# Kernel tuning notes

Hardware: AMD Instinct MI355X
Metric: run time of the kernel (lower is better)

The kernel has to match this reference:

```python
"""Hybrid YOCO-style decoder trunk: gated linear attention (GLA) self-decoder layer(s), then multi-head latent attention (MLA) cross-decoder layer(s) that all read ONE shared compressed K/V built from the residual stream after the last GLA layer.

Every layer: [half-step SwiGLU] -> [token mixer] -> [half-step SwiGLU] (Conformer macaron). Every sub-layer uses sandwich RMSNorm plus adaLN shift/scale/gate from a per-sequence conditioning vector c.
Inputs: x (BATCH, SEQ, D_MODEL) float32, c (BATCH, D_MODEL) float32, positions (BATCH, SEQ) int32, plus parameters.
Output: (BATCH, SEQ, D_MODEL).
"""
import jax, jax.numpy as jnp
from jax import lax

D_MODEL = 1024
BATCH = 8
SEQ = 4096
DEPTH = 2

N_A_LAYERS = DEPTH // 2
N_B_LAYERS = DEPTH - N_A_LAYERS
N_SUBLAYERS = 3
GLA_HEADS = 4
GLA_DK = D_MODEL // 2 // GLA_HEADS
GLA_DV = D_MODEL // GLA_HEADS
GLA_GATE_RANK = 16
GLA_TAU = 16.0
GLA_CHUNK = 64
MLA_HEADS = 8
QK_NOPE = 128
QK_ROPE = 64
V_HEAD = 128
KV_LORA = 256
Q_LORA = 384
ROPE_THETA = 10000.0
Q_BLOCK = 128
D_FF = 2816
EPS = 1e-6
MAX_POS_OFFSET = 1024


def rmsnorm(x, g):
    xf = x.astype(jnp.float32)
    y = xf * lax.rsqrt(jnp.mean(xf * xf, axis=-1, keepdims=True) + EPS)
    return (y * g.astype(jnp.float32)).astype(x.dtype)


def swiglu(h, w_gu, w_down):
    gate, up = jnp.split(h @ w_gu, 2, axis=-1)
    return (jax.nn.silu(gate) * up) @ w_down


def sublayer(x, shift, scale, gate, g_pre, g_post, fn, res_weight):
    h = rmsnorm(x, g_pre) * (1 + scale[:, None, :]) + shift[:, None, :]
    return x + res_weight * gate[:, None, :] * rmsnorm(fn(h), g_post)


def rope_tables(positions):
    inv_freq = ROPE_THETA ** (-jnp.arange(0, QK_ROPE, 2, dtype=jnp.float32) / QK_ROPE)
    ang = positions.astype(jnp.float32)[..., None] * inv_freq
    return jnp.cos(ang), jnp.sin(ang)


def apply_rope(x, cos, sin):
    cos = cos.astype(x.dtype)
    sin = sin.astype(x.dtype)
    x1, x2 = jnp.split(x, 2, axis=-1)
    return jnp.concatenate([x1 * cos - x2 * sin, x1 * sin + x2 * cos], axis=-1)


def gla_chunked(q, k, v, log_a):
    '''Causal gated linear attention, S_t = diag(a_t) S_{t-1} + k_t^T v_t, o_t = q_t S_t.
    q, k, log_a: (B, S, H, DK); v: (B, S, H, DV). Chunkwise: intra-chunk quadratic, inter-chunk state scan.'''
    B, S, H, DK = q.shape
    C = GLA_CHUNK
    N = S // C
    f32 = jnp.float32

    def chunks(t):
        return t.astype(f32).reshape(B, N, C, H, t.shape[-1]).transpose(0, 3, 1, 2, 4)

    q, k, v, log_a = chunks(q) * DK ** -0.5, chunks(k), chunks(v), chunks(log_a)
    b = jnp.cumsum(log_a, axis=3)
    b_last = b[:, :, :, -1:, :]
    q_dec = q * jnp.exp(b)
    k_dec = k * jnp.exp(-b)
    causal = jnp.tril(jnp.ones((C, C), dtype=bool))
    att = jnp.where(causal, jnp.einsum('bhnid,bhnjd->bhnij', q_dec, k_dec), 0.0)
    o_intra = jnp.einsum('bhnij,bhnjv->bhniv', att, v)
    upd = jnp.einsum('bhncd,bhncv->bhndv', k * jnp.exp(b_last - b), v)
    decay = jnp.exp(b_last[:, :, :, 0, :])

    def step(state, inp):
        dec, u = inp
        return dec[..., None] * state + u, state

    s0 = jnp.zeros((B, H, DK, v.shape[-1]), f32)
    _, states = lax.scan(step, s0, (jnp.moveaxis(decay, 2, 0), jnp.moveaxis(upd, 2, 0)))
    states = jnp.moveaxis(states, 0, 2)
    o = o_intra + jnp.einsum('bhncd,bhndv->bhncv', q_dec, states)
    return o.transpose(0, 2, 3, 1, 4).reshape(B, S, H, v.shape[-1])


def gla_mixer(h, w_in, w_gate_up, b_gate, g_out, w_out):
    B, S, _ = h.shape
    kd = GLA_HEADS * GLA_DK
    vd = GLA_HEADS * GLA_DV
    q, k, v, g_low, r = jnp.split(h @ w_in, [kd, 2 * kd, 2 * kd + vd, 2 * kd + vd + GLA_GATE_RANK], axis=-1)
    log_a = jax.nn.log_sigmoid((g_low @ w_gate_up + b_gate).astype(jnp.float32)) / GLA_TAU
    o = gla_chunked(q.reshape(B, S, GLA_HEADS, GLA_DK), k.reshape(B, S, GLA_HEADS, GLA_DK),
                    v.reshape(B, S, GLA_HEADS, GLA_DV), log_a.reshape(B, S, GLA_HEADS, GLA_DK))
    o = rmsnorm(o, g_out).astype(h.dtype).reshape(B, S, vd)
    return (o * jax.nn.silu(r)) @ w_out


def mla_shared_kv(h, w_kv_a, g_kv, w_kv_b, cos, sin):
    '''Shared key/value side of MLA: compressed latent, per-head keys/values, decoupled rotary key.'''
    B, S, _ = h.shape
    c_kv, k_pe = jnp.split(h @ w_kv_a, [KV_LORA], axis=-1)
    c_kv = rmsnorm(c_kv, g_kv)
    k_rope = apply_rope(k_pe, cos, sin)
    kv = (c_kv @ w_kv_b).reshape(B, S, MLA_HEADS, QK_NOPE + V_HEAD)
    k_nope, v = jnp.split(kv, [QK_NOPE], axis=-1)
    return k_nope, k_rope, v


def mla_mixer(h, k_nope, k_rope, v, w_dq, g_q, w_uq, w_out, cos, sin):
    B, S, _ = h.shape
    c_q = rmsnorm(h @ w_dq, g_q)
    q = (c_q @ w_uq).reshape(B, S, MLA_HEADS, QK_NOPE + QK_ROPE)
    q_nope, q_rope = jnp.split(q, [QK_NOPE], axis=-1)
    q_rope = apply_rope(q_rope, cos[:, :, None, :], sin[:, :, None, :])
    scale = (QK_NOPE + QK_ROPE) ** -0.5
    nb = S // Q_BLOCK
    qn_blocks = q_nope.reshape(B, nb, Q_BLOCK, MLA_HEADS, QK_NOPE).transpose(1, 0, 2, 3, 4)
    qr_blocks = q_rope.reshape(B, nb, Q_BLOCK, MLA_HEADS, QK_ROPE).transpose(1, 0, 2, 3, 4)
    key_pos = jnp.arange(S)
    neg = jnp.finfo(jnp.float32).min

    def attend(args):
        qn, qr, blk = args
        s = (jnp.einsum('bqhd,bkhd->bhqk', qn, k_nope) +
             jnp.einsum('bqhr,bkr->bhqk', qr, k_rope)).astype(jnp.float32) * scale
        q_pos = blk * Q_BLOCK + jnp.arange(Q_BLOCK)
        s = jnp.where(key_pos[None, :] <= q_pos[:, None], s, neg)
        p = jax.nn.softmax(s, axis=-1).astype(v.dtype)
        return jnp.einsum('bhqk,bkhv->bqhv', p, v)

    o = lax.map(attend, (qn_blocks, qr_blocks, jnp.arange(nb)))
    o = o.transpose(1, 0, 2, 3, 4).reshape(B, S, MLA_HEADS * V_HEAD)
    return o @ w_out


def setup_inputs(seed: int = 0) -> dict:
    key = jax.random.key(seed)
    ks = jax.random.split(key, 24)
    D = D_MODEL
    f32 = jnp.float32

    def w(k, shape, fan_in):
        return jax.random.normal(k, shape, f32) * fan_in ** -0.5

    def gain(k, shape):
        return 1.0 + 0.1 * jax.random.normal(k, shape, f32)

    def bias(k, shape):
        return 0.01 * jax.random.normal(k, shape, f32)

    gla_in_cols = 2 * GLA_HEADS * GLA_DK + 2 * GLA_HEADS * GLA_DV + GLA_GATE_RANK
    offsets = jax.random.randint(ks[2], (BATCH, 1), 0, MAX_POS_OFFSET, dtype=jnp.int32)
    return {
        'x': jax.random.normal(ks[0], (BATCH, SEQ, D), f32),
        'c': jax.random.normal(ks[1], (BATCH, D), f32),
        'positions': offsets + jnp.arange(SEQ, dtype=jnp.int32)[None, :],
        'cond_w': w(ks[3], (DEPTH, D, 3 * N_SUBLAYERS * D), D),
        'cond_b': bias(ks[4], (DEPTH, 3 * N_SUBLAYERS * D)),
        'norm_g': gain(ks[5], (DEPTH, N_SUBLAYERS, 2, D)),
        'ffn_w_gu': w(ks[6], (DEPTH, 2, D, 2 * D_FF), D),
        'ffn_w_down': w(ks[7], (DEPTH, 2, D_FF, D), D_FF),
        'gla_w_in': w(ks[8], (N_A_LAYERS, D, gla_in_cols), D),
        'gla_w_gate_up': w(ks[9], (N_A_LAYERS, GLA_GATE_RANK, GLA_HEADS * GLA_DK), GLA_GATE_RANK),
        'gla_b_gate': 0.1 * jax.random.normal(ks[10], (N_A_LAYERS, GLA_HEADS * GLA_DK), f32),
        'gla_g_out': gain(ks[11], (N_A_LAYERS, GLA_DV)),
        'gla_w_out': w(ks[12], (N_A_LAYERS, GLA_HEADS * GLA_DV, D), GLA_HEADS * GLA_DV),
        'kv_g_in': gain(ks[13], (D,)),
        'kv_cond_w': w(ks[14], (D, 2 * D), D),
        'kv_cond_b': bias(ks[15], (2 * D,)),
        'mla_w_kv_a': w(ks[16], (D, KV_LORA + QK_ROPE), D),
        'mla_g_kv': gain(ks[17], (KV_LORA,)),
        'mla_w_kv_b': w(ks[18], (KV_LORA, MLA_HEADS * (QK_NOPE + V_HEAD)), KV_LORA),
        'mla_w_dq': w(ks[19], (N_B_LAYERS, D, Q_LORA), D),
        'mla_g_q': gain(ks[20], (N_B_LAYERS, Q_LORA)),
        'mla_w_uq': w(ks[21], (N_B_LAYERS, Q_LORA, MLA_HEADS * (QK_NOPE + QK_ROPE)), Q_LORA),
        'mla_w_out': w(ks[22], (N_B_LAYERS, MLA_HEADS * V_HEAD, D), MLA_HEADS * V_HEAD),
    }


def reference(x, c, positions, cond_w, cond_b, norm_g, ffn_w_gu, ffn_w_down,
              gla_w_in, gla_w_gate_up, gla_b_gate, gla_g_out, gla_w_out,
              kv_g_in, kv_cond_w, kv_cond_b, mla_w_kv_a, mla_g_kv, mla_w_kv_b,
              mla_w_dq, mla_g_q, mla_w_uq, mla_w_out):
    cos, sin = rope_tables(positions)
    c_act = jax.nn.silu(c)
    k_nope = k_rope = v_shared = None
    for layer in range(DEPTH):
        mods = jnp.split(c_act @ cond_w[layer] + cond_b[layer], 3 * N_SUBLAYERS, axis=-1)
        g = norm_g[layer]
        x = sublayer(x, mods[0], mods[1], mods[2], g[0, 0], g[0, 1],
                     lambda h: swiglu(h, ffn_w_gu[layer, 0], ffn_w_down[layer, 0]), 0.5)
        if layer < N_A_LAYERS:
            i = layer
            x = sublayer(x, mods[3], mods[4], mods[5], g[1, 0], g[1, 1],
                         lambda h: gla_mixer(h, gla_w_in[i], gla_w_gate_up[i], gla_b_gate[i],
                                             gla_g_out[i], gla_w_out[i]), 1.0)
        else:
            i = layer - N_A_LAYERS
            x = sublayer(x, mods[3], mods[4], mods[5], g[1, 0], g[1, 1],
                         lambda h: mla_mixer(h, k_nope, k_rope, v_shared, mla_w_dq[i], mla_g_q[i],
                                             mla_w_uq[i], mla_w_out[i], cos, sin), 1.0)
        x = sublayer(x, mods[6], mods[7], mods[8], g[2, 0], g[2, 1],
                     lambda h: swiglu(h, ffn_w_gu[layer, 1], ffn_w_down[layer, 1]), 0.5)
        if layer == N_A_LAYERS - 1:
            kv_shift, kv_scale = jnp.split(c_act @ kv_cond_w + kv_cond_b, 2, axis=-1)
            h_kv = rmsnorm(x, kv_g_in) * (1 + kv_scale[:, None, :]) + kv_shift[:, None, :]
            k_nope, k_rope, v_shared = mla_shared_kv(h_kv, mla_w_kv_a, mla_g_kv, mla_w_kv_b, cos, sin)
    return x
```

## Files before the change

### kernel.hip

```cpp
#include <hip/hip_runtime.h>
#include <hip/hip_cooperative_groups.h>
#include <cstdio>
namespace cg = cooperative_groups;

#define LAS __attribute__((address_space(3)))
#define DI __device__ __forceinline__
typedef unsigned short bf16_t;
typedef short bf16x8 __attribute__((ext_vector_type(8)));
typedef float f32x2 __attribute__((ext_vector_type(2)));
typedef float f32x4 __attribute__((ext_vector_type(4)));
typedef float f32x16 __attribute__((ext_vector_type(16)));
typedef unsigned u32x2 __attribute__((ext_vector_type(2)));
typedef unsigned u32x4 __attribute__((ext_vector_type(4)));
typedef __bf16 bf16v2 __attribute__((ext_vector_type(2)));

#ifndef MULTI_LAUNCH
#define MULTI_LAUNCH 0
#endif
#ifndef DUP_MASK
#define DUP_MASK 0u
#endif

constexpr int T = 32768, D = 1024, SEQ = 4096, NB = 8, DFF = 2816;
constexpr int NTHREADS = 512;
// ... 82 lines not shown
#pragma unroll
        for (int ai = 0; ai < 2; ++ai)
#pragma unroll
            for (int m = 0; m < 4; ++m) { float* rowp = C + (size_t)(row0 + ai * HALF + m * 16) * ldc + col0;
#pragma unroll
                for (int bj = 0; bj < 2; ++bj)
#pragma unroll
                    for (int n = 0; n < 2; ++n) *(f32x4*)(rowp + bj * HALF + n * 16) = acc[ai][bj][m][n]; }
    }
};
struct EpiBf16 {
    static constexpr bool PERM = true;
    bf16_t* O; int ldc; float* glow; int glow_pn;
    DI void operator()(const f32x4 (&acc)[2][2][4][2], const Unit& u, int wr, int wc, int fr, int fq) const {
        const int row0 = u.pm * BM + wr * 64 + fr, col0 = u.pn * BM + wc * 32 + 8 * fq;
        const bool gl = (glow != nullptr) && (u.pn == glow_pn) && (wc == 0) && (fq < 2);
#pragma unroll
        for (int ai = 0; ai < 2; ++ai)
#pragma unroll
            for (int m = 0; m < 4; ++m) { const int row = row0 + ai * HALF + m * 16; bf16_t* rowp = O + (size_t)row * ldc + col0;
#pragma unroll
                for (int bj = 0; bj < 2; ++bj) { const f32x4 v0 = acc[ai][bj][m][0], v1 = acc[ai][bj][m][1];
                    u32x4 pk; pk[0] = pk2(v0[0], v0[1]); pk[1] = pk2(v0[2], v0[3]); pk[2] = pk2(v1[0], v1[1]); pk[3] = pk2(v1[2], v1[3]);
                    *(u32x4*)(rowp + bj * HALF) = pk;
                    if (bj == 0 && gl) { *(f32x4*)(glow + (size_t)row * 16 + 8 * fq) = v0; *(f32x4*)(glow + (size_t)row * 16 + 8 * fq + 4) = v1; } } }
    }
};
struct EpiSwiglu {
    static constexpr bool PERM = true;
    bf16_t* O;
    DI void operator()(const f32x4 (&acc)[2][2][4][2], const Unit& u, int wr, int wc, int fr, int fq) const {
        const int row0 = u.pm * BM + wr * 64 + fr, col0 = u.pn * HALF + wc * 32 + 8 * fq;
#pragma unroll
        for (int ai = 0; ai < 2; ++ai)
#pragma unroll
            for (int m = 0; m < 4; ++m) { bf16_t* rowp = O + (size_t)(row0 + ai * HALF + m * 16) * DFF + col0;
                const f32x4 g0 = acc[ai][0][m][0], g1 = acc[ai][0][m][1], u0 = acc[ai][1][m][0], u1 = acc[ai][1][m][1];
                u32x4 pk;
                pk[0] = pk2(silu_f(g0[0]) * u0[0], silu_f(g0[1]) * u0[1]); pk[1] = pk2(silu_f(g0[2]) * u0[2], silu_f(g0[3]) * u0[3]);
                pk[2] = pk2(silu_f(g1[0]) * u1[0], silu_f(g1[1]) * u1[1]); pk[3] = pk2(silu_f(g1[2]) * u1[2], silu_f(g1[3]) * u1[3]);
                *(u32x4*)rowp = pk; }
    }
};

template <class Epi>
DI void gemm_phase(LAS unsigned char* lds, const Gemm g, const StaticOrder& S, const Epi& E) {
    const int tid = lthread(), wid = __builtin_amdgcn_readfirstlane(tid >> 6), lane = tid & 63, wr = wid >> 2, wc = wid & 3, fr = lane & 15, fq = lane >> 4;
    const int K = g.K, nt = K / BK;
    unsigned voffA[2], voffB[2];
#pragma unroll
    for (int i = 0; i < 2; ++i) { int R, C; stage_rc(tid * 16 + i * 8192, R, C); const int Rb = Epi::PERM ? ((R & ~31) + perm32(R & 31)) : R;
        voffA[i] = (unsigned)(R * K + C) * 2u; voffB[i] = (unsigned)(Rb * K + C) * 2u; }
    const size_t kstep = (size_t)(BK * 2);
    const size_t hstep = (size_t)HALF * K * 2;
    const size_t tstep = 2 * hstep;
    const unsigned ldsw = (unsigned)wid * 1024u;
    const int aoff = lds_byte(wr * 64 + fr, fq * 8), boff = lds_byte(wc * 32 + fr, fq * 8);
#define PG8_SA(b, h) (((b) * 2 + (h)) * HTB)
#define PG8_SB(b, h) ((4 + (b) * 2 + (h)) * HTB)
#define PG8_STAGE(bufoff, gbase, voff) do { _Pragma("unroll") for (int _i = 0; _i < 2; ++_i) \
        __builtin_amdgcn_global_load_lds((const unsigned*)((const char*)(gbase) + (voff)[_i]), (LAS unsigned*)(lds + (bufoff) + ldsw + _i * 8192), 16, 0, 0); } while (0)
#define PG8_LDA(dst, b, h) do { _Pragma("unroll") for (int m = 0; m < 4; ++m) _Pragma("unroll") for (int k = 0; k < 2; ++k) dst[m][k] = *(const LAS bf16x8*)(lds + PG8_SA(b, h) + aoff + m * 2048 + k * 1024); } while (0)
#define PG8_LDB(dst, b, h) do { _Pragma("unroll") for (int n = 0; n < 2; ++n) _Pragma("unroll") for (int k = 0; k < 2; ++k) dst[n][k] = *(const LAS bf16x8*)(lds + PG8_SB(b, h) + boff + n * 2048 + k * 1024); } while (0)
#define PG8_MMA(ai, bj, At, Bt) do { __builtin_amdgcn_s_setprio(1); _Pragma("unroll") for (int m = 0; m < 4; ++m) _Pragma("unroll") for (int n = 0; n < 2; ++n) _Pragma("unroll") for (int k = 0; k < 2; ++k) \
        acc[ai][bj][m][n] = __builtin_amdgcn_mfma_f32_16x16x32_bf16(Bt[n][k], At[m][k], acc[ai][bj][m][n], 0, 0, 0); __builtin_amdgcn_s_setprio(0); } while (0)
#define PG8_WAIT_V(n) asm volatile("s_waitcnt vmcnt(" #n ")" ::: "memory")
#define PG8_WAIT_L(n) asm volatile("s_waitcnt lgkmcnt(" #n ")" ::: "memory")
#define PG8_BAR __builtin_amdgcn_s_barrier()
#define PG8_SCHED __builtin_amdgcn_sched_barrier(0)
    Unit cur, nxt; int ui = 0;
    if (!S.next(0, cur)) return;
    f32x4 acc[2][2][4][2];
#pragma unroll
    for (int a = 0; a < 2; ++a)
#pragma unroll
        for (int b = 0; b < 2; ++b)
#pragma unroll
            for (int m = 0; m < 4; ++m)
#pragma unroll
                for (int n = 0; n < 2; ++n) acc[a][b][m][n] = (f32x4){0.f, 0.f, 0.f, 0.f};
    bf16x8 At[4][2], B0[2][2], B1[2][2];
    const char* cA = (const char*)g.A + (size_t)cur.pm * tstep; const char* cB = (const char*)g.Bt + (size_t)cur.pn * tstep;
    PG8_STAGE(PG8_SB(0, 0), cB, voffB); PG8_STAGE(PG8_SA(0, 0), cA, voffA); PG8_STAGE(PG8_SB(0, 1), cB + hstep, voffB); PG8_STAGE(PG8_SA(0, 1), cA + hstep, voffA);
    if (wr == 1) PG8_BAR;
    PG8_WAIT_V(4); PG8_BAR;
    PG8_STAGE(PG8_SB(1, 0), cB + kstep, voffB); PG8_STAGE(PG8_SA(1, 0), cA + kstep, voffA); PG8_STAGE(PG8_SB(1, 1), cB + hstep + kstep, voffB);
    PG8_WAIT_V(6); PG8_BAR;
    for (;;) {
        const bool has_next = S.next(ui + 1, nxt);
        const char* nA = has_next ? (const char*)g.A + (size_t)nxt.pm * tstep : cA; const char* nB = has_next ? (const char*)g.Bt + (size_t)nxt.pn * tstep : cB;
        for (int t = 0; t < nt; t += 2) {
            const bool last = (t == nt - 2);
            const char* a1 = cA + (size_t)(t + 1) * kstep;
            const char* a2 = last ? nA : cA + (size_t)(t + 2) * kstep; const char* b2 = last ? nB : cB + (size_t)(t + 2) * kstep;
            const char* a3 = a2 + kstep; const char* b3 = b2 + kstep;
            PG8_LDB(B0, 0, 0); PG8_SCHED; PG8_LDA(At, 0, 0); PG8_STAGE(PG8_SA(1, 1), a1 + hstep, voffA);
            PG8_WAIT_L(8); PG8_BAR; PG8_WAIT_L(0); PG8_MMA(0, 0, At, B0); PG8_BAR; PG8_SCHED;
            PG8_LDB(B1, 0, 1); PG8_STAGE(PG8_SB(0, 0), b2, voffB);
            PG8_BAR; PG8_WAIT_L(0); PG8_MMA(0, 1, At, B1); PG8_BAR;
            PG8_LDA(At, 0, 1); PG8_STAGE(PG8_SA(0, 0), a2, voffA);
            PG8_BAR; PG8_WAIT_L(0); PG8_MMA(1, 0, At, B0); PG8_BAR; PG8_SCHED;
            PG8_STAGE(PG8_SB(0, 1), b2 + hstep, voffB);
            PG8_WAIT_V(6); PG8_BAR; PG8_MMA(1, 1, At, B1); PG8_BAR;
            PG8_LDB(B0, 1, 0); PG8_SCHED; PG8_LDA(At, 1, 0); PG8_STAGE(PG8_SA(0, 1), a2 + hstep, voffA);
            PG8_WAIT_L(8); PG8_BAR; PG8_WAIT_L(0); PG8_MMA(0, 0, At, B0); PG8_BAR; PG8_SCHED;
            PG8_LDB(B1, 1, 1); PG8_STAGE(PG8_SB(1, 0), b3, voffB);
            PG8_BAR; PG8_WAIT_L(0); PG8_MMA(0, 1, At, B1); PG8_BAR;
            PG8_LDA(At, 1, 1); PG8_STAGE(PG8_SA(1, 0), a3, voffA);
            PG8_BAR; PG8_WAIT_L(0); PG8_MMA(1, 0, At, B0); PG8_BAR; PG8_SCHED;
            PG8_STAGE(PG8_SB(1, 1), b3 + hstep, voffB);
            PG8_WAIT_V(6); PG8_BAR; PG8_MMA(1, 1, At, B1); PG8_BAR;
        }
        E(acc, cur, wr, wc, fr, fq);
        if (!has_next) break;
#pragma unroll
        for (int a = 0; a < 2; ++a)
#pragma unroll
            for (int b = 0; b < 2; ++b)
#pragma unroll
                for (int m = 0; m < 4; ++m)
#pragma unroll
                    for (int n = 0; n < 2; ++n) acc[a][b][m][n] = (f32x4){0.f, 0.f, 0.f, 0.f};
        cur = nxt; cA = nA; cB = nB; ++ui;
    }
    PG8_WAIT_V(0);
    if (wr == 0) PG8_BAR;
    PG8_BAR;
#undef PG8_SA
#undef PG8_SB
#undef PG8_STAGE
#undef PG8_LDA
#undef PG8_LDB
#undef PG8_MMA
#undef PG8_WAIT_V
#undef PG8_WAIT_L
#undef PG8_BAR
#undef PG8_SCHED
}
}

enum { WM_ID = 0, WM_GU, WM_GIN, WM_LIM320, WM_LIM384 };
DI int wmap(int mode, int r) {
    switch (mode) {
        case WM_GU: { const int t = r >> 8, w = r & 255; return w < 128 ? t * 128 + w : DFF + t * 128 + (w - 128); }
        case WM_GIN: return r < 2048 ? r : (r < 3072 ? r + 16 : (r < 3088 ? r - 1024 : -1));
        case WM_LIM320: return r < 320 ? r : -1;
        case WM_LIM384: return r < 384 ? r : -1;
        default: return r;
    }
}
DI void convert_w(LAS unsigned char* lds, const float* __restrict__ src, int K, int N, bf16_t* __restrict__ dst, int Nd, int mode) {
    LAS float* tile = (LAS float*)lds;
    const int tid = lthread(), ntk = K >> 6, ntiles = (Nd >> 6) * ntk;
    for (int t = lblock(); t < ntiles; t += gridDim.x) {
        const int r0 = (t / ntk) << 6, k0 = (t % ntk) << 6;
        { const int j = tid & 63, i0 = tid >> 6; const int n = wmap(mode, r0 + j);
#pragma unroll
          for (int ii = 0; ii < 8; ++ii) { const int i = i0 + ii * 8; tile[i * 65 + j] = (n >= 0) ? src[(size_t)(k0 + i) * N + n] : 0.f; } }
        __syncthreads();
        { const int i = tid & 63, j0 = tid >> 6;
#pragma unroll
          for (int jj = 0; jj < 8; ++jj) { const int j = j0 + jj * 8; dst[(size_t)(r0 + j) * K + k0 + i] = f2bf(tile[i * 65 + j]); } }
        __syncthreads();
    }
}
DI void convert_ffn(LAS unsigned char* lds, const Prm& p, int l, int f) {
    const int idx = l * 2 + f;
    convert_w(lds, p.ffn_gu + (size_t)idx * 1024 * 5632, 1024, 5632, (bf16_t*)(p.ws + OFF_WGU), 5632, WM_GU);
    convert_w(lds, p.ffn_dn + (size_t)idx * 2816 * 1024, 2816, 1024, (bf16_t*)(p.ws + OFF_WDN), 1024, WM_ID);
}

DI void mods_phase(LAS unsigned char* lds, const Prm& p) {
    LAS float* cact = (LAS float*)lds;
    LAS float* red = (LAS float*)(lds + 32768);
    const int tid = lthread();
    for (int i = tid; i < 8192; i += NTHREADS) cact[i] = silu_f(p.c[i]);
    __syncthreads();
    float* mods = (float*)(p.ws + OFF_MODS); float* kvm = (float*)(p.ws + OFF_KVMODS);
    for (int item = lblock(); item < 320; item += gridDim.x) {
        const int col0 = item * 64;
        const float* W; int N, cc; const float* bias; float* out; int obs;
        if (col0 < 18432) { const int l = col0 / 9216; cc = col0 - l * 9216; W = p.cond_w + (size_t)l * 1024 * 9216; N = 9216; bias = p.cond_b + l * 9216; out = mods + (size_t)l * 8 * 9216; obs = 9216; }
        else { cc = col0 - 18432; W = p.kv_cond_w; N = 2048; bias = p.kv_cond_b; out = kvm; obs = 2048; }
        const int j = tid & 63, kg = tid >> 6;
        float a0 = 0.f, a1 = 0.f, a2 = 0.f, a3 = 0.f, a4 = 0.f, a5 = 0.f, a6 = 0.f, a7 = 0.f;
        const float* wp = W + (size_t)(kg * 128) * N + cc + j;
#pragma unroll 4
        for (int k = 0; k < 128; ++k) { const float w = wp[(size_t)k * N]; const int kk = kg * 128 + k;
            a0 += cact[kk] * w; a1 += cact[1024 + kk] * w; a2 += cact[2048 + kk] * w; a3 += cact[3072 + kk] * w;
            a4 += cact[4096 + kk] * w; a5 += cact[5120 + kk] * w; a6 += cact[6144 + kk] * w; a7 += cact[7168 + kk] * w; }
        red[(kg * 8 + 0) * 64 + j] = a0; red[(kg * 8 + 1) * 64 + j] = a1; red[(kg * 8 + 2) * 64 + j] = a2; red[(kg * 8 + 3) * 64 + j] = a3;
        red[(kg * 8 + 4) * 64 + j] = a4; red[(kg * 8 + 5) * 64 + j] = a5; red[(kg * 8 + 6) * 64 + j] = a6; red[(kg * 8 + 7) * 64 + j] = a7;
        __syncthreads();
        { const int b = tid >> 6; float s = bias[cc + j];
#pragma unroll
          for (int q = 0; q < 8; ++q) s += red[(q * 8 + b) * 64 + j];
          out[(size_t)b * obs + cc + j] = s; }
        __syncthreads();
    }
}
DI void rope_tables(const Prm& p) {
    float* COS = (float*)(p.ws + OFF_COS); float* SIN = (float*)(p.ws + OFF_SIN);
    const int gt = lblock() * NTHREADS + lthread(), nth = gridDim.x * NTHREADS;
    for (int idx = gt; idx < T * 32; idx += nth) {
        const int t = idx >> 5, i = idx & 31;
        const float inv = powf(10000.f, -(float)(2 * i) / 64.f);
        const float ang = (float)p.pos[t] * inv;
        COS[idx] = cosf(ang); SIN[idx] = sinf(ang);
    }
}

struct RowP {
    const float* xin; const float* y; float* xout; float rw; const float* gate; int gate_bs; const float* g_post;
    const float* g1; const float* sh1; const float* sc1; int bs1; bf16_t* h1;
    const float* g2; const float* sh2; const float* sc2; int bs2; bf16_t* h2;
};
DI void rowwise_phase(const RowP& a) {
    const int tidx_ = lthread(); const int lane = tidx_ & 63, gw = lblock() * 8 + (tidx_ >> 6), nw = gridDim.x * 8;
    for (int row = gw; row < T; row += nw) {
        const int b = row >> 12;
        f32x4 xv[4];
#pragma unroll
        for (int i = 0; i < 4; ++i) xv[i] = *(const f32x4*)(a.xin + (size_t)row * D + i * 256 + lane * 4);
        if (a.y) {
            f32x4 yv[4]; float ss = 0.f;
#pragma unroll
            for (int i = 0; i < 4; ++i) { yv[i] = *(const f32x4*)(a.y + (size_t)row * D + i * 256 + lane * 4);
                ss += yv[i][0] * yv[i][0] + yv[i][1] * yv[i][1] + yv[i][2] * yv[i][2] + yv[i][3] * yv[i][3]; }
            ss = wave_sum(ss);
            const float rstd = rsqrtf(ss * (1.f / D) + EPS) * a.rw;
#pragma unroll
            for (int i = 0; i < 4; ++i) { const int col = i * 256 + lane * 4;
                const f32x4 gt = *(const f32x4*)(a.gate + (size_t)b * a.gate_bs + col), gp = *(const f32x4*)(a.g_post + col);
                xv[i] = xv[i] + gt * (yv[i] * rstd) * gp;
                *(f32x4*)(a.xout + (size_t)row * D + col) = xv[i]; }
        }
        if (a.h1) {
            float ss = 0.f;
#pragma unroll
            for (int i = 0; i < 4; ++i) ss += xv[i][0] * xv[i][0] + xv[i][1] * xv[i][1] + xv[i][2] * xv[i][2] + xv[i][3] * xv[i][3];
            ss = wave_sum(ss);
            const float rstd = rsqrtf(ss * (1.f / D) + EPS);
#pragma unroll
            for (int i = 0; i < 4; ++i) { const int col = i * 256 + lane * 4;
                const f32x4 g = *(const f32x4*)(a.g1 + col), sc = *(const f32x4*)(a.sc1 + (size_t)b * a.bs1 + col), sh = *(const f32x4*)(a.sh1 + (size_t)b * a.bs1 + col);
                const f32x4 hv = (xv[i] * rstd) * g * (sc + 1.f) + sh;
                u32x2 pk; pk[0] = pk2(hv[0], hv[1]); pk[1] = pk2(hv[2], hv[3]);
                *(u32x2*)(a.h1 + (size_t)row * D + col) = pk; }
            if (a.h2) {
#pragma unroll
                for (int i = 0; i < 4; ++i) { const int col = i * 256 + lane * 4;
                    const f32x4 g = *(const f32x4*)(a.g2 + col), sc = *(const f32x4*)(a.sc2 + (size_t)b * a.bs2 + col), sh = *(const f32x4*)(a.sh2 + (size_t)b * a.bs2 + col);
                    const f32x4 hv = (xv[i] * rstd) * g * (sc + 1.f) + sh;
                    u32x2 pk; pk[0] = pk2(hv[0], hv[1]); pk[1] = pk2(hv[2], hv[3]);
                    *(u32x2*)(a.h2 + (size_t)row * D + col) = pk; }
            }
        }
    }
}

DI void ckv_phase(const Prm& p) {
    const float* raw = (const float*)(p.ws + OFF_Y); bf16_t* ckvn = (bf16_t*)(p.ws + OFF_CKVN); bf16_t* krope = (bf16_t*)(p.ws + OFF_KROPE);
    const float* COS = (const float*)(p.ws + OFF_COS); const float* SIN = (const float*)(p.ws + OFF_SIN);
    const int tidx_ = lthread(); const int lane = tidx_ & 63, gw = lblock() * 8 + (tidx_ >> 6), nw = gridDim.x * 8;
    for (int row = gw; row < T; row += nw) {
        const f32x4 v = *(const f32x4*)(raw + (size_t)row * 512 + lane * 4);
        float ss = wave_sum(v[0] * v[0] + v[1] * v[1] + v[2] * v[2] + v[3] * v[3]);
        const float rstd = rsqrtf(ss * (1.f / 256.f) + EPS);
        const f32x4 g = *(const f32x4*)(p.g_kv + lane * 4);
        u32x2 pk; pk[0] = pk2(v[0] * rstd * g[0], v[1] * rstd * g[1]); pk[1] = pk2(v[2] * rstd * g[2], v[3] * rstd * g[3]);
        *(u32x2*)(ckvn + (size_t)row * 256 + lane * 4) = pk;
        if (lane < 32) {
            const float x1 = raw[(size_t)row * 512 + 256 + lane], x2 = raw[(size_t)row * 512 + 288 + lane];
            const float c = COS[(size_t)row * 32 + lane], s = SIN[(size_t)row * 32 + lane];
            krope[(size_t)row * 64 + lane] = f2bf(x1 * c - x2 * s);
            krope[(size_t)row * 64 + 32 + lane] = f2bf(x1 * s + x2 * c);
        }
    }
}
DI void cq_phase(const Prm& p) {
    const float* raw = (const float*)(p.ws + OFF_Y); bf16_t* cqn = (bf16_t*)(p.ws + OFF_Y + (size_t)T * 512 * 4);
    const int tidx_ = lthread(); const int lane = tidx_ & 63, gw = lblock() * 8 + (tidx_ >> 6), nw = gridDim.x * 8;
    for (int row = gw; row < T; row += nw) {
        f32x2 v[3]; float ss = 0.f;
#pragma unroll
        for (int i = 0; i < 3; ++i) { v[i] = *(const f32x2*)(raw + (size_t)row * 512 + i * 128 + lane * 2); ss += v[i][0] * v[i][0] + v[i][1] * v[i][1]; }
        ss = wave_sum(ss);
        const float rstd = rsqrtf(ss * (1.f / 384.f) + EPS);
#pragma unroll
        for (int i = 0; i < 3; ++i) { const f32x2 g = *(const f32x2*)(p.g_q + i * 128 + lane * 2);
            *(unsigned*)(cqn + (size_t)row * 384 + i * 128 + lane * 2) = pk2(v[i][0] * rstd * g[0], v[i][1] * rstd * g[1]); }
    }
}
DI void gla_gate_phase(const Prm& p) {
    const float* og = (const float*)(p.ws + OFF_Y); const bf16_t* proj = (const bf16_t*)(p.ws + OFF_BIG); bf16_t* hout = (bf16_t*)(p.ws + OFF_H);
    const float* oint = (const float*)(p.ws + OFF_BIG);
    const int tidx_ = lthread(); const int lane = tidx_ & 63, gw = lblock() * 8 + (tidx_ >> 6), nw = gridDim.x * 8;
    for (int row = gw; row < T; row += nw) {
        f32x4 v[4]; float ss = 0.f;
#pragma unroll
        for (int i = 0; i < 4; ++i) { v[i] = *(const f32x4*)(og + (size_t)row * D + lane * 16 + i * 4) + *(const f32x4*)(oint + (size_t)row * 1664 + lane * 16 + i * 4);
            ss += v[i][0] * v[i][0] + v[i][1] * v[i][1] + v[i][2] * v[i][2] + v[i][3] * v[i][3]; }
#pragma unroll
        for (int o = 8; o > 0; o >>= 1) ss += __shfl_xor(ss, o);
        const float rstd = rsqrtf(ss * (1.f / 256.f) + EPS);
        const u32x4 r0 = *(const u32x4*)(proj + (size_t)row * 3328 + 2048 + lane * 16), r1 = *(const u32x4*)(proj + (size_t)row * 3328 + 2048 + lane * 16 + 8);
        const int gc = (lane & 15) * 16;
        u32x4 o0, o1;
#pragma unroll
        for (int i = 0; i < 4; ++i) {
            const f32x4 g = *(const f32x4*)(p.gla_g_out + gc + i * 4);
            const unsigned ra = (i < 2) ? r0[2 * i] : r1[2 * (i - 2)], rb = (i < 2) ? r0[2 * i + 1] : r1[2 * (i - 2) + 1];
            const float e0 = v[i][0] * rstd * g[0] * silu_f(lo_f(ra)), e1 = v[i][1] * rstd * g[1] * silu_f(hi_f(ra));
            const float e2 = v[i][2] * rstd * g[2] * silu_f(lo_f(rb)), e3 = v[i][3] * rstd * g[3] * silu_f(hi_f(rb));
            if (i < 2) { o0[2 * i] = pk2(e0, e1); o0[2 * i + 1] = pk2(e2, e3); } else { o1[2 * (i - 2)] = pk2(e0, e1); o1[2 * (i - 2) + 1] = pk2(e2, e3); }
        }
        *(u32x4*)(hout + (size_t)row * D + lane * 16) = o0; *(u32x4*)(hout + (size_t)row * D + lane * 16 + 8) = o1;
    }
}

DI bf16_t* gla_vt_ptr(unsigned char* ws, int ci) { return (bf16_t*)(ci < 1536 ? ws + OFF_VTA + (size_t)ci * 32768 : ws + OFF_CKVN + (size_t)(ci - 1536) * 32768); }
DI void gla_chunk_phase(LAS unsigned char* lds, const Prm& p) {
    const int tid = lthread(), wid = __builtin_amdgcn_readfirstlane(tid >> 6), lane = tid & 63, r = lane & 31, hf = lane >> 5;
    LAS float* GL = (LAS float*)(lds);
    LAS float* LA = (LAS float*)(lds + 4096);
    LAS unsigned char* ATT = lds + 4096;
    LAS float* SEG = (LAS float*)(lds + 36864);
    LAS float* BL = (LAS float*)(lds + 38912);
    LAS unsigned char* QD = lds + 39424;
    LAS unsigned char* KD = lds + 56832;
    LAS unsigned char* KUT = lds + 74240;
    LAS unsigned char* VTs = lds + 92672;
    const bf16_t* proj = (const bf16_t*)(p.ws + OFF_BIG); const float* glow = (const float*)(p.ws + OFF_GLOW); float* og = (float*)(p.ws + OFF_Y);
    bf16_t* QDg = (bf16_t*)(p.ws + OFF_H); bf16_t* KUTg = (bf16_t*)(p.ws + OFF_H + (size_t)2048 * 16384); float* DECg = (float*)(p.ws + OFF_DEC);
    const float qscale = 0.08838834764831845f;
    const int seg = tid >> 7, c = tid & 127;
    const int kp = tid >> 4, kc8 = tid & 15;
    const int vpp = tid >> 5, vc8 = tid & 31;
    const int grow = tid >> 2, gc4 = tid & 3;
    for (int ci = lblock(); ci < 2048; ci += gridDim.x) {
        const int b = ci >> 8, h = (ci >> 6) & 3, n = ci & 63;
        const size_t t0 = (size_t)b * SEQ + (size_t)n * 64;
        float wg[16];
#pragma unroll
        for (int q = 0; q < 16; ++q) wg[q] = p.gla_w_gate_up[q * 512 + h * 128 + c];
        const float bg = p.gla_b_gate[h * 128 + c];
        u32x4 qraw[2], kraw[2], vraw[4]; f32x4 glraw = {0.f, 0.f, 0.f, 0.f};
#pragma unroll
        for (int i = 0; i < 2; ++i) { const bf16_t* rp = proj + (t0 + 2 * kp + i) * 3328 + h * 128 + kc8 * 8; qraw[i] = *(const u32x4*)rp; kraw[i] = *(const u32x4*)(rp + 512); }
#pragma unroll
        for (int i = 0; i < 4; ++i) vraw[i] = *(const u32x4*)(proj + (t0 + 2 * vpp + (i & 1) + 32 * (i >> 1)) * 3328 + 1024 + h * 256 + vc8 * 8);
        if (tid < 256) glraw = *(const f32x4*)(glow + (t0 + grow) * 16 + gc4 * 4);
        if (tid < 256) *(LAS f32x4*)(GL + grow * 16 + gc4 * 4) = glraw;
        __syncthreads();
        float bs[16]; float run = 0.f;
#pragma unroll
        for (int i = 0; i < 16; ++i) { const int row = seg * 16 + i; float z = bg;
            const f32x4 g0 = *(const LAS f32x4*)(GL + row * 16), g1 = *(const LAS f32x4*)(GL + row * 16 + 4), g2 = *(const LAS f32x4*)(GL + row * 16 + 8), g3 = *(const LAS f32x4*)(GL + row * 16 + 12);
            z += g0[0] * wg[0] + g0[1] * wg[1] + g0[2] * wg[2] + g0[3] * wg[3] + g1[0] * wg[4] + g1[1] * wg[5] + g1[2] * wg[6] + g1[3] * wg[7]
               + g2[0] * wg[8] + g2[1] * wg[9] + g2[2] * wg[10] + g2[3] * wg[11] + g3[0] * wg[12] + g3[1] * wg[13] + g3[2] * wg[14] + g3[3] * wg[15];
            const float ls = fminf(z, 0.f) - __logf(1.f + __expf(-fabsf(z)));
            run += ls * 0.0625f; bs[i] = run; }
        SEG[seg * 128 + c] = run;
        __syncthreads();
        { float off = 0.f;
#pragma unroll
          for (int s = 0; s < 3; ++s) off += (s < seg) ? SEG[s * 128 + c] : 0.f;
#pragma unroll
          for (int i = 0; i < 16; ++i) LA[(seg * 16 + i) * 128 + c] = bs[i] + off;
          if (seg == 3) BL[c] = bs[15] + off; }
        __syncthreads();
        {
            const f32x4 l0 = *(const LAS f32x4*)(BL + kc8 * 8), l1 = *(const LAS f32x4*)(BL + kc8 * 8 + 4);
            f32x4 ba0 = *(const LAS f32x4*)(LA + (2 * kp) * 128 + kc8 * 8), ba1 = *(const LAS f32x4*)(LA + (2 * kp) * 128 + kc8 * 8 + 4);
            f32x4 bb0 = *(const LAS f32x4*)(LA + (2 * kp + 1) * 128 + kc8 * 8), bb1 = *(const LAS f32x4*)(LA + (2 * kp + 1) * 128 + kc8 * 8 + 4);
            u32x4 qd0, kd0, qd1, kd1;
            const int kcol = (kp ^ ((kc8 & 7) << 2)) * 4;
#pragma unroll
            for (int j2 = 0; j2 < 4; ++j2) {
                const float bl_a = (j2 < 2) ? l0[2 * j2] : l1[2 * (j2 - 2)], bl_b = (j2 < 2) ? l0[2 * j2 + 1] : l1[2 * (j2 - 2) + 1];
// ... 220 lines not shown
                    s0 = MFMA32(a0, qf[ks], s0); s1 = MFMA32(a1, qf[ks], s1);
                    }
                const bool diag = (kbase + 63 > q0 + 32 * wid);
                float mx = -1e30f;
#pragma unroll
                for (int q = 0; q < 16; ++q) {
                    float v0 = s0[q] * SC, v1 = s1[q] * SC;
                    if (diag) { const int key = kbase + crow(q, hf); if (key > qpos) v0 = -1e30f; if (key + 32 > qpos) v1 = -1e30f; }
                    s0[q] = v0; s1[q] = v1; mx = fmaxf(mx, fmaxf(v0, v1)); }
                mx = fmaxf(mx, __shfl_xor(mx, 32));
                const float mn = fmaxf(m, mx), alpha = __builtin_amdgcn_exp2f(m - mn);
                m = mn;
                float ls = 0.f;
#pragma unroll
                for (int q = 0; q < 16; ++q) { s0[q] = __builtin_amdgcn_exp2f(s0[q] - mn); s1[q] = __builtin_amdgcn_exp2f(s1[q] - mn); ls += s0[q] + s1[q]; }
                l = l * alpha + ls;
#pragma unroll
                for (int d = 0; d < 4; ++d)
#pragma unroll
                    for (int q = 0; q < 16; ++q) O[d][q] *= alpha;
                bf16x8 pb[2][2];
#pragma unroll
                for (int s = 0; s < 2; ++s) {
                    u32x4 t0, t1;
#pragma unroll
                    for (int j2 = 0; j2 < 4; ++j2) { t0[j2] = pk2(s0[8 * s + 2 * j2], s0[8 * s + 2 * j2 + 1]); t1[j2] = pk2(s1[8 * s + 2 * j2], s1[8 * s + 2 * j2 + 1]); }
                    pb[0][s] = __builtin_bit_cast(bf16x8, t0); pb[1][s] = __builtin_bit_cast(bf16x8, t1); }
#pragma unroll
                for (int d = 0; d < 4; ++d) {
#pragma unroll
                    for (int ksub = 0; ksub < 2; ++ksub)
#pragma unroll
                        for (int s = 0; s < 2; ++s) {
                            const int imm = d * 32 * VT_STRIDE + 32 * (((2 * ksub + s) ^ d) & 3);
                            const u32x2 lo = *(const LAS u32x2*)(vtb + vrd0 + imm);
                            const u32x2 hi = *(const LAS u32x2*)(vtb + vrd1 + imm);
                            u32x4 av; av[0] = lo[0]; av[1] = lo[1]; av[2] = hi[0]; av[3] = hi[1];
                            O[d] = MFMA32(__builtin_bit_cast(bf16x8, av), pb[ksub][s], O[d]); }
                }
            }
            if (more) ATT_STORE(cur ^ 1);
            __syncthreads();
        }
#undef ATT_LOAD
#undef ATT_STORE
        l += __shfl_xor(l, 32);
        const float inv = 1.f / l;
#pragma unroll
        for (int d = 0; d < 4; ++d)
#pragma unroll
            for (int g4 = 0; g4 < 4; ++g4) { u32x2 pk; pk[0] = pk2(O[d][4 * g4] * inv, O[d][4 * g4 + 1] * inv); pk[1] = pk2(O[d][4 * g4 + 2] * inv, O[d][4 * g4 + 3] * inv);
                *(u32x2*)(AO + qrow * D + h * 128 + 32 * d + 8 * g4 + 4 * hf) = pk; }
    }
}


#define XB_TMO      128
#define XB_XCNT(j)  (256  + 64 * (j))
#define XB_XSUB(j)  (1280 + 64 * (j))
#define XB_XGEN(j)  (2304 + 64 * (j))
#define XB_TOP      3328
#define XB_TOPGEN   3392
#define XCD_BAR_WORDS 3456
#define XB_SPIN_CAP (1u << 22)
DI unsigned xb_ld(unsigned* p)              { return __hip_atomic_load(p, __ATOMIC_RELAXED, __HIP_MEMORY_SCOPE_AGENT); }
DI unsigned xb_add(unsigned* p, unsigned v) { return __hip_atomic_fetch_add(p, v, __ATOMIC_RELAXED, __HIP_MEMORY_SCOPE_AGENT); }
DI unsigned xb_xcc_id() { return (unsigned)__builtin_amdgcn_s_getreg((3 << 11) | 20) & 0xFu; }
#define XB_SPIN(cond, bar) do { unsigned _sp = 0; while (cond) { __builtin_amdgcn_s_sleep(1); \
    if ((++_sp & 255u) == 0u) { if (xb_ld(&(bar)[XB_TMO])) break; if (_sp > XB_SPIN_CAP) { atomicAdd(&(bar)[XB_TMO], 1u); break; } } } } while (0)
struct XcdBarrier { unsigned* bar; unsigned x; volatile LAS unsigned* st; };
DI XcdBarrier xcd_barrier_post(unsigned* bar, volatile LAS unsigned* st) {
    XcdBarrier b; b.bar = bar; b.x = xb_xcc_id(); b.st = st;
    if (threadIdx.x == 0) (void)xb_add(&bar[XB_XCNT(b.x)], 1u);
    return b;
}
DI void xcd_barrier_complete(unsigned* bar, unsigned x, unsigned& nloc, unsigned& nx) {
    const unsigned G = gridDim.x * gridDim.y * gridDim.z;
    unsigned sum, cnt, mine, sp = 0u;
    for (;;) {
        sum = 0u; cnt = 0u; mine = 0u;
#pragma unroll
        for (unsigned j = 0; j < 16; ++j) { const unsigned c = xb_ld(&bar[XB_XCNT(j)]); sum += c; cnt += (c > 0u) ? 1u : 0u; mine = (j == x) ? c : mine; }
        if (sum == G) break;
        __builtin_amdgcn_s_sleep(1);
        if ((++sp & 255u) == 0u) { if (xb_ld(&bar[XB_TMO])) break; if (sp > XB_SPIN_CAP) { atomicAdd(&bar[XB_TMO], 1u); break; } }
    }
    nloc = mine > 0u ? mine : 1u; nx = cnt > 0u ? cnt : 1u;
}
DI void xcd_barrier(const XcdBarrier& b) {
    asm volatile("s_waitcnt vmcnt(0)" ::: "memory");
    __syncthreads();
    if (threadIdx.x == 0) {
        unsigned* bar = b.bar;
        __builtin_amdgcn_s_waitcnt(0);
        unsigned nloc = b.st[0], nx = b.st[1];
        if (nloc == 0u) { xcd_barrier_complete(bar, b.x, nloc, nx); b.st[0] = nloc; b.st[1] = nx; }
        const unsigned old = xb_add(&bar[XB_XSUB(b.x)], 1u);
        const unsigned gen = old / nloc;
        if (old + 1u == (gen + 1u) * nloc) {
            __builtin_amdgcn_fence(__ATOMIC_RELEASE, "agent");
            asm volatile("s_waitcnt vmcnt(0)" ::: "memory");
            const unsigned og = xb_add(&bar[XB_TOP], 1u);
            const unsigned tg = og / nx;
            if (og + 1u == (tg + 1u) * nx) xb_add(&bar[XB_TOPGEN], 1u);
            else XB_SPIN(xb_ld(&bar[XB_TOPGEN]) == tg, bar);
            __builtin_amdgcn_fence(__ATOMIC_ACQUIRE, "agent");
            xb_add(&bar[XB_XGEN(b.x)], 1u);
            asm volatile("s_waitcnt vmcnt(0)" ::: "memory");
        } else {
            XB_SPIN(xb_ld(&bar[XB_XGEN(b.x)]) == gen, bar);
            __builtin_amdgcn_fence(__ATOMIC_ACQUIRE, "agent");
            asm volatile("s_waitcnt vmcnt(0)" ::: "memory");
        }
    }
    __syncthreads();
}

__global__ void __launch_bounds__(NTHREADS) fwd_megakernel(Prm p) {
    extern __shared__ __attribute__((aligned(16))) unsigned char lds_raw[];
    LAS unsigned char* lds = (LAS unsigned char*)lds_raw;
    cg::grid_group grid = cg::this_grid();
    if (threadIdx.x < 4) ((LAS unsigned*)(lds + 131072))[threadIdx.x] = 0u;
    __syncthreads();
    XcdBarrier xbar = xcd_barrier_post((unsigned*)(p.ws + OFF_BAR), (volatile LAS unsigned*)(lds + 131072));
    unsigned char* ws = p.ws;
    float* mods = (float*)(ws + OFF_MODS); float* kvm = (float*)(ws + OFF_KVMODS);
    bf16_t* H = (bf16_t*)(ws + OFF_H); float* Y = (float*)(ws + OFF_Y); bf16_t* BIG = (bf16_t*)(ws + OFF_BIG);
    const int G = gridDim.x, cblk = lblock();
#pragma unroll 1
    for (int ph = p.ph_lo; ph < p.ph_hi; ++ph) {
#if DUP_MASK
      const int nrep = ((DUP_MASK >> ph) & 1u) ? 2 : 1;
#pragma unroll 1
      for (int rep = 0; rep < nrep; ++rep)
#endif
        switch (ph) {
        case PH_PRO: {
            mods_phase(lds, p);
            rope_tables(p);
            convert_w(lds, p.gla_w_in, 1024, 3088, (bf16_t*)(ws + OFF_WGIN), 3328, WM_GIN);
            convert_w(lds, p.gla_w_out, 1024, 1024, (bf16_t*)(ws + OFF_WGOUT), 1024, WM_ID);
            convert_w(lds, p.w_kv_a, 1024, 320, (bf16_t*)(ws + OFF_WKVA), 512, WM_LIM320);
            convert_w(lds, p.w_kv_b, 256, 2048, (bf16_t*)(ws + OFF_WKVB), 2048, WM_ID);
            convert_w(lds, p.w_dq, 1024, 384, (bf16_t*)(ws + OFF_WDQ), 512, WM_LIM384);
            convert_w(lds, p.w_uq, 384, 1536, (bf16_t*)(ws + OFF_WUQ), 1536, WM_ID);
            convert_w(lds, p.w_mout, 1024, 1024, (bf16_t*)(ws + OFF_WMOUT), 1024, WM_ID);
            convert_ffn(lds, p, 0, 0);
        } break;
        case PH_ROW0: case PH_ROW1: case PH_ROW2: case PH_ROW3: case PH_ROW4: case PH_ROW5: case PH_ROW6: {
            const int ps = (ph == PH_ROW0) ? -1 : (ph == PH_ROW1) ? 0 : (ph == PH_ROW2) ? 1 : (ph == PH_ROW3) ? 2 : (ph == PH_ROW4) ? 3 : (ph == PH_ROW5) ? 4 : 5;
            RowP a;
            a.xin = (ph <= PH_ROW1) ? p.x : p.out; a.y = nullptr; a.xout = p.out; a.rw = 0.f; a.gate = nullptr; a.gate_bs = 9216; a.g_post = nullptr;
            a.g1 = nullptr; a.sh1 = nullptr; a.sc1 = nullptr; a.bs1 = 9216; a.h1 = nullptr; a.g2 = nullptr; a.sh2 = nullptr; a.sc2 = nullptr; a.bs2 = 2048; a.h2 = nullptr;
            if (ps >= 0) { const int l = ps / 3, s = ps % 3; a.y = Y; a.rw = (s == 1) ? 1.f : 0.5f;
                a.gate = mods + (size_t)l * 8 * 9216 + (3 * s + 2) * 1024; a.g_post = p.norm_g + ((l * 3 + s) * 2 + 1) * 1024; }
            const int pre = ps + 1;
            if (pre < 6) { const int l = pre / 3, s = pre % 3; a.h1 = H; a.g1 = p.norm_g + ((l * 3 + s) * 2) * 1024;
                a.sh1 = mods + (size_t)l * 8 * 9216 + (3 * s) * 1024; a.sc1 = mods + (size_t)l * 8 * 9216 + (3 * s + 1) * 1024; }
            if (ph == PH_ROW3) { a.h2 = BIG; a.g2 = p.kv_g_in; a.sh2 = kvm; a.sc2 = kvm + 1024; }
            rowwise_phase(a);
            if (ph == PH_ROW1) convert_ffn(lds, p, 0, 1);
            if (ph == PH_ROW3) convert_ffn(lds, p, 1, 0);
            if (ph == PH_ROW4) convert_ffn(lds, p, 1, 1);
        } break;
        case PH_A_G1: case PH_B_G1: case PH_C_G1: case PH_D_G1: {
            pg8::Gemm g{H, (const bf16_t*)(ws + OFF_WGU), T, 5632, 1024}; pg8::StaticOrder S; S.init(T, 5632, G, cblk);
            pg8::EpiSwiglu E{BIG};
            pg8::gemm_phase<pg8::EpiSwiglu>(lds, g, S, E);
        } break;
        case PH_A_G2: case PH_B_G2: case PH_C_G2: case PH_D_G2: case PH_GOUT: case PH_MOUT: case PH_KVA: {
            pg8::Gemm g; pg8::EpiF32 E;
            if (ph == PH_GOUT) { g = pg8::Gemm{H, (const bf16_t*)(ws + OFF_WGOUT), T, 1024, 1024}; E = pg8::EpiF32{Y, 1024}; }
            else if (ph == PH_MOUT) { g = pg8::Gemm{H, (const bf16_t*)(ws + OFF_WMOUT), T, 1024, 1024}; E = pg8::EpiF32{Y, 1024}; }
            else if (ph == PH_KVA) { g = pg8::Gemm{BIG, (const bf16_t*)(ws + OFF_WKVA), T, 512, 1024}; E = pg8::EpiF32{Y, 512}; }
            else { g = pg8::Gemm{BIG, (const bf16_t*)(ws + OFF_WDN), T, 1024, 2816}; E = pg8::EpiF32{Y, 1024}; }
            pg8::StaticOrder S; S.init(T, g.N, G, cblk);
            pg8::gemm_phase<pg8::EpiF32>(lds, g, S, E);
        } break;
        case PH_GIN: case PH_UQ: {
            pg8::Gemm g; pg8::EpiBf16 E;
            if (ph == PH_GIN) { g = pg8::Gemm{H, (const bf16_t*)(ws + OFF_WGIN), T, 3328, 1024}; E = pg8::EpiBf16{BIG, 3328, (float*)(ws + OFF_GLOW), 12}; }
            else { g = pg8::Gemm{(const bf16_t*)(ws + OFF_Y + (size_t)T * 512 * 4), (const bf16_t*)(ws + OFF_WUQ), T, 1536, 384}; E = pg8::EpiBf16{(bf16_t*)(ws + OFF_BIG + (size_t)T * 2048 * 2), 1536, nullptr, -1}; }
            pg8::StaticOrder S; S.init(T, g.N, G, cblk);
            pg8::gemm_phase<pg8::EpiBf16>(lds, g, S, E);
        } break;
        case PH_GLA_CHUNK: gla_chunk_phase(lds, p); break;
        case PH_GLA_SCAN: gla_scan_phase(lds, p); break;
        case PH_GLA_GATE: gla_gate_phase(p); break;
        case PH_CKV: ckv_phase(p); break;
        case PH_DQ_KVB: {
            { pg8::Gemm g{H, (const bf16_t*)(ws + OFF_WDQ), T, 512, 1024}; pg8::EpiF32 E{Y, 512}; pg8::StaticOrder S; S.init(T, 512, G, cblk);
              pg8::gemm_phase<pg8::EpiF32>(lds, g, S, E); }
            { pg8::Gemm g{(const bf16_t*)(ws + OFF_CKVN), (const bf16_t*)(ws + OFF_WKVB), T, 2048, 256}; pg8::EpiBf16 E{BIG, 2048, nullptr, -1}; pg8::StaticOrder S; S.init(T, 2048, G, cblk);
              pg8::gemm_phase<pg8::EpiBf16>(lds, g, S, E); }
        } break;
        case PH_CQ: cq_phase(p); break;
        case PH_ATTN: attn_phase(lds, p); break;
        default: break;
        }
        if (ph + 1 < p.ph_hi) { if (p.ph_hi > NPH) grid.sync(); else xcd_barrier(xbar); }
    }
}

extern "C" void kernel_launch(void* const* d_in, const int* in_sizes, int n_in, void* d_out, int out_size, void* d_ws, size_t ws_size, hipStream_t stream) {
    static int grid_blocks = 0;
    if (grid_blocks == 0) {
        if (n_in != 23 || ws_size < WS_END) { fprintf(stderr, "kernel_launch: unexpected n_in %d / ws %zu (need %zu)\n", n_in, ws_size, (size_t)WS_END); grid_blocks = -1; return; }
        int dev = 0, cus = 0, per_cu = 0;
        (void)hipGetDevice(&dev);
        (void)hipDeviceGetAttribute(&cus, hipDeviceAttributeMultiprocessorCount, dev);
        if (hipFuncSetAttribute((const void*)fwd_megakernel, hipFuncAttributeMaxDynamicSharedMemorySize, LDS_BYTES) != hipSuccess) { fprintf(stderr, "kernel_launch: hipFuncSetAttribute failed\n"); grid_blocks = -1; return; }
        if (hipOccupancyMaxActiveBlocksPerMultiprocessor(&per_cu, (const void*)fwd_megakernel, NTHREADS, LDS_BYTES) != hipSuccess || per_cu < 1) { fprintf(stderr, "kernel_launch: occupancy query says %d\n", per_cu); per_cu = 1; }
        (void)hipGetLastError();
        grid_blocks = cus * 1;
        fprintf(stderr, "kernel_launch: cus %d per_cu %d grid %d\n", cus, per_cu, grid_blocks);
    }
    if (grid_blocks < 0) return;
    Prm p{};
    p.x = (const float*)d_in[0]; p.c = (const float*)d_in[1]; p.pos = (const int*)d_in[2]; p.cond_w = (const float*)d_in[3]; p.cond_b = (const float*)d_in[4];
    p.norm_g = (const float*)d_in[5]; p.ffn_gu = (const float*)d_in[6]; p.ffn_dn = (const float*)d_in[7]; p.gla_w_in = (const float*)d_in[8];
    p.gla_w_gate_up = (const float*)d_in[9]; p.gla_b_gate = (const float*)d_in[10]; p.gla_g_out = (const float*)d_in[11]; p.gla_w_out = (const float*)d_in[12];
    p.kv_g_in = (const float*)d_in[13]; p.kv_cond_w = (const float*)d_in[14]; p.kv_cond_b = (const float*)d_in[15]; p.w_kv_a = (const float*)d_in[16];
    p.g_kv = (const float*)d_in[17]; p.w_kv_b = (const float*)d_in[18]; p.w_dq = (const float*)d_in[19]; p.g_q = (const float*)d_in[20];
    p.w_uq = (const float*)d_in[21]; p.w_mout = (const float*)d_in[22];
    p.out = (float*)d_out; p.ws = (unsigned char*)d_ws;
    (void)hipMemsetAsync((unsigned char*)d_ws + OFF_BAR, 0, 16384, stream);
#if MULTI_LAUNCH
    for (int ph = 0; ph < NPH; ++ph) {
        p.ph_lo = ph; p.ph_hi = ph + 1;
        hipLaunchKernelGGL(fwd_megakernel, dim3(grid_blocks), dim3(NTHREADS), LDS_BYTES, stream, p);
    }
#else
    p.ph_lo = 0; p.ph_hi = NPH;
    void* args[] = {&p};
    hipError_t e = hipLaunchCooperativeKernel((const void*)fwd_megakernel, dim3(grid_blocks), dim3(NTHREADS), args, LDS_BYTES, stream);
    if (e != hipSuccess) fprintf(stderr, "cooperative launch failed: %s (grid %d)\n", hipGetErrorString(e), grid_blocks);
#endif
}
```

Baseline: 4.680 ms.

## Store sublayer GEMM outputs in bf16 and vectorize weight conversion

The down-projection, GLA-out and MLA-out GEMMs now write their outputs to Y as bf16 through the bf16 epilogue instead of fp32. The rowwise residual phase reads them back as packed bf16 and converts to fp32, which halves the bytes written and read for these intermediate activations. Separately, the fp32-to-bf16 weight conversion now uses 128-bit loads when the column mapping is contiguous, plus packed 128-bit stores. The cost is rounding the sublayer outputs to bf16 before the post-RMSNorm, a small accuracy risk.

```diff
diff --git a/kernel.hip b/kernel.hip
--- a/kernel.hip
+++ b/kernel.hip
@@ -258,15 +258,25 @@
 DI void convert_w(LAS unsigned char* lds, const float* __restrict__ src, int K, int N, bf16_t* __restrict__ dst, int Nd, int mode) {
     LAS float* tile = (LAS float*)lds;
     const int tid = lthread(), ntk = K >> 6, ntiles = (Nd >> 6) * ntk;
+    const int lk = tid >> 3, lj = (tid & 7) * 8;
+    const int sj = tid >> 3, sk = (tid & 7) * 8;
     for (int t = lblock(); t < ntiles; t += gridDim.x) {
         const int r0 = (t / ntk) << 6, k0 = (t % ntk) << 6;
-        { const int j = tid & 63, i0 = tid >> 6; const int n = wmap(mode, r0 + j);
-#pragma unroll
-          for (int ii = 0; ii < 8; ++ii) { const int i = i0 + ii * 8; tile[i * 65 + j] = (n >= 0) ? src[(size_t)(k0 + i) * N + n] : 0.f; } }
-        __syncthreads();
-        { const int i = tid & 63, j0 = tid >> 6;
-#pragma unroll
-          for (int jj = 0; jj < 8; ++jj) { const int j = j0 + jj * 8; dst[(size_t)(r0 + j) * K + k0 + i] = f2bf(tile[i * 65 + j]); } }
+        const int n0 = wmap(mode, r0 + lj), n7 = wmap(mode, r0 + lj + 7);
+        const float* sp = src + (size_t)(k0 + lk) * N;
+        if (n0 >= 0 && n7 == n0 + 7 && ((N & 3) == 0) && ((n0 & 3) == 0)) {
+            const f32x4 a = *(const f32x4*)(sp + n0), b = *(const f32x4*)(sp + n0 + 4);
+            tile[lk * 65 + lj] = a[0]; tile[lk * 65 + lj + 1] = a[1]; tile[lk * 65 + lj + 2] = a[2]; tile[lk * 65 + lj + 3] = a[3];
+            tile[lk * 65 + lj + 4] = b[0]; tile[lk * 65 + lj + 5] = b[1]; tile[lk * 65 + lj + 6] = b[2]; tile[lk * 65 + lj + 7] = b[3];
+        } else {
+#pragma unroll
+            for (int j = 0; j < 8; ++j) { const int n = wmap(mode, r0 + lj + j); tile[lk * 65 + lj + j] = (n >= 0) ? sp[n] : 0.f; }
+        }
+        __syncthreads();
+        { u32x4 pk;
+#pragma unroll
+          for (int j2 = 0; j2 < 4; ++j2) pk[j2] = pk2(tile[(sk + 2 * j2) * 65 + sj], tile[(sk + 2 * j2 + 1) * 65 + sj]);
+          *(u32x4*)(dst + (size_t)(r0 + sj) * K + k0 + sk) = pk; }
         __syncthreads();
     }
 }
@@ -317,7 +327,7 @@
 }
 
 struct RowP {
-    const float* xin; const float* y; float* xout; float rw; const float* gate; int gate_bs; const float* g_post;
+    const float* xin; const bf16_t* y; float* xout; float rw; const float* gate; int gate_bs; const float* g_post;
     const float* g1; const float* sh1; const float* sc1; int bs1; bf16_t* h1;
     const float* g2; const float* sh2; const float* sc2; int bs2; bf16_t* h2;
 };
@@ -331,7 +341,8 @@
         if (a.y) {
             f32x4 yv[4]; float ss = 0.f;
 #pragma unroll
-            for (int i = 0; i < 4; ++i) { yv[i] = *(const f32x4*)(a.y + (size_t)row * D + i * 256 + lane * 4);
+            for (int i = 0; i < 4; ++i) { const u32x2 yr = *(const u32x2*)(a.y + (size_t)row * D + i * 256 + lane * 4);
+                yv[i][0] = lo_f(yr[0]); yv[i][1] = hi_f(yr[0]); yv[i][2] = lo_f(yr[1]); yv[i][3] = hi_f(yr[1]);
                 ss += yv[i][0] * yv[i][0] + yv[i][1] * yv[i][1] + yv[i][2] * yv[i][2] + yv[i][3] * yv[i][3]; }
             ss = wave_sum(ss);
             const float rstd = rsqrtf(ss * (1.f / D) + EPS) * a.rw;
@@ -858,7 +869,7 @@
             RowP a;
             a.xin = (ph <= PH_ROW1) ? p.x : p.out; a.y = nullptr; a.xout = p.out; a.rw = 0.f; a.gate = nullptr; a.gate_bs = 9216; a.g_post = nullptr;
             a.g1 = nullptr; a.sh1 = nullptr; a.sc1 = nullptr; a.bs1 = 9216; a.h1 = nullptr; a.g2 = nullptr; a.sh2 = nullptr; a.sc2 = nullptr; a.bs2 = 2048; a.h2 = nullptr;
-            if (ps >= 0) { const int l = ps / 3, s = ps % 3; a.y = Y; a.rw = (s == 1) ? 1.f : 0.5f;
+            if (ps >= 0) { const int l = ps / 3, s = ps % 3; a.y = (const bf16_t*)Y; a.rw = (s == 1) ? 1.f : 0.5f;
                 a.gate = mods + (size_t)l * 8 * 9216 + (3 * s + 2) * 1024; a.g_post = p.norm_g + ((l * 3 + s) * 2 + 1) * 1024; }
             const int pre = ps + 1;
             if (pre < 6) { const int l = pre / 3, s = pre % 3; a.h1 = H; a.g1 = p.norm_g + ((l * 3 + s) * 2) * 1024;
@@ -874,19 +885,17 @@
             pg8::EpiSwiglu E{BIG};
             pg8::gemm_phase<pg8::EpiSwiglu>(lds, g, S, E);
         } break;
-        case PH_A_G2: case PH_B_G2: case PH_C_G2: case PH_D_G2: case PH_GOUT: case PH_MOUT: case PH_KVA: {
-            pg8::Gemm g; pg8::EpiF32 E;
-            if (ph == PH_GOUT) { g = pg8::Gemm{H, (const bf16_t*)(ws + OFF_WGOUT), T, 1024, 1024}; E = pg8::EpiF32{Y, 1024}; }
-            else if (ph == PH_MOUT) { g = pg8::Gemm{H, (const bf16_t*)(ws + OFF_WMOUT), T, 1024, 1024}; E = pg8::EpiF32{Y, 1024}; }
-            else if (ph == PH_KVA) { g = pg8::Gemm{BIG, (const bf16_t*)(ws + OFF_WKVA), T, 512, 1024}; E = pg8::EpiF32{Y, 512}; }
-            else { g = pg8::Gemm{BIG, (const bf16_t*)(ws + OFF_WDN), T, 1024, 2816}; E = pg8::EpiF32{Y, 1024}; }
-            pg8::StaticOrder S; S.init(T, g.N, G, cblk);
+        case PH_KVA: {
+            pg8::Gemm g{BIG, (const bf16_t*)(ws + OFF_WKVA), T, 512, 1024}; pg8::EpiF32 E{Y, 512}; pg8::StaticOrder S; S.init(T, 512, G, cblk);
             pg8::gemm_phase<pg8::EpiF32>(lds, g, S, E);
         } break;
-        case PH_GIN: case PH_UQ: {
+        case PH_GIN: case PH_UQ: case PH_A_G2: case PH_B_G2: case PH_C_G2: case PH_D_G2: case PH_GOUT: case PH_MOUT: {
             pg8::Gemm g; pg8::EpiBf16 E;
             if (ph == PH_GIN) { g = pg8::Gemm{H, (const bf16_t*)(ws + OFF_WGIN), T, 3328, 1024}; E = pg8::EpiBf16{BIG, 3328, (float*)(ws + OFF_GLOW), 12}; }
-            else { g = pg8::Gemm{(const bf16_t*)(ws + OFF_Y + (size_t)T * 512 * 4), (const bf16_t*)(ws + OFF_WUQ), T, 1536, 384}; E = pg8::EpiBf16{(bf16_t*)(ws + OFF_BIG + (size_t)T * 2048 * 2), 1536, nullptr, -1}; }
+            else if (ph == PH_UQ) { g = pg8::Gemm{(const bf16_t*)(ws + OFF_Y + (size_t)T * 512 * 4), (const bf16_t*)(ws + OFF_WUQ), T, 1536, 384}; E = pg8::EpiBf16{(bf16_t*)(ws + OFF_BIG + (size_t)T * 2048 * 2), 1536, nullptr, -1}; }
+            else if (ph == PH_GOUT) { g = pg8::Gemm{H, (const bf16_t*)(ws + OFF_WGOUT), T, 1024, 1024}; E = pg8::EpiBf16{(bf16_t*)Y, 1024, nullptr, -1}; }
+            else if (ph == PH_MOUT) { g = pg8::Gemm{H, (const bf16_t*)(ws + OFF_WMOUT), T, 1024, 1024}; E = pg8::EpiBf16{(bf16_t*)Y, 1024, nullptr, -1}; }
+            else { g = pg8::Gemm{BIG, (const bf16_t*)(ws + OFF_WDN), T, 1024, 2816}; E = pg8::EpiBf16{(bf16_t*)Y, 1024, nullptr, -1}; }
             pg8::StaticOrder S; S.init(T, g.N, G, cblk);
             pg8::gemm_phase<pg8::EpiBf16>(lds, g, S, E);
         } break;
```

Result: faster. 4.519 ms (-3.4%).
